# Kernel tuning notes

Measured on AMD Instinct MI355X. Metric: run time of the kernel, lower is better.

The kernel has to match this reference:

```python
import jax, jax.numpy as jnp
from jax import lax
import numpy as np

D_MODEL = 1024
BATCH = 1
SEQ = 16384
DEPTH = 4
DEC_BATCH = 32
DEC_SEQ = 32
PAST_LEN = 2048

CHUNK = 64
D_FF = 4 * D_MODEL
N_AB_LAYERS = (DEPTH + 1) // 2
N_C_LAYERS = DEPTH // 2
RET_HEADS = 4
RET_DK = D_MODEL // 16
RET_DV = D_MODEL // 8
ROPE_BASE = 10000.0
HG_HEADS = 4
HG_DK = D_MODEL // 8
HG_DV = D_MODEL // 8
AB_IN = 2 * RET_HEADS * RET_DK + 2 * RET_HEADS * RET_DV + 2 * HG_HEADS * HG_DK + 2 * HG_HEADS * HG_DV
AB_OUT = RET_HEADS * RET_DV + HG_HEADS * HG_DV
RW_N = 64
RW_HEADS = D_MODEL // RW_N
RW_DECAY_LORA = 64
RW_AAA_LORA = 64
RW_MV_LORA = 32
RW_GATE_LORA = 160
NORM_EPS = 1e-6
RW_LN_EPS = 64e-5


def _rmsnorm(x, g):
    xf = x.astype(jnp.float32)
    y = xf * lax.rsqrt(jnp.mean(xf * xf, -1, keepdims=True) + NORM_EPS)
    return (y * g.astype(jnp.float32)).astype(x.dtype)


def _head_rms(o):
    return o * lax.rsqrt(jnp.mean(o * o, -1, keepdims=True) + NORM_EPS)


def _rotary(x, pos):
    half = x.shape[-1] // 2
    inv = ROPE_BASE ** (-jnp.arange(half, dtype=jnp.float32) / half)
    ang = pos[:, None] * inv[None, :]
    cos = jnp.cos(ang)[None, :, None, :]
    sin = jnp.sin(ang)[None, :, None, :]
    x1, x2 = x[..., :half], x[..., half:]
    return jnp.concatenate([x1 * cos - x2 * sin, x1 * sin + x2 * cos], -1)


def _chunked_scan(step, s0, *seqs):
    b, t = seqs[0].shape[:2]
    l = min(t, CHUNK)
    n = t // l
    blocks = tuple(jnp.moveaxis(a.reshape((b, n, l) + a.shape[2:]), 1, 0) for a in seqs)
    s, out = lax.scan(lambda s, xs: step(s, *xs), s0, blocks)
    out = jnp.moveaxis(out, 0, 1)
    return out.reshape((b, t) + out.shape[3:]), s


def _retention_step(s, q, k, v):
    l = q.shape[1]
    log_g = jnp.log1p(-jnp.exp2(-5.0 - jnp.arange(RET_HEADS, dtype=jnp.float32)))
    idx = jnp.arange(l, dtype=jnp.float32)
    rel = idx[:, None] - idx[None, :]
    dmat = jnp.exp(jnp.where(rel[None] >= 0, rel[None] * log_g[:, None, None], -jnp.inf))
    scores = jnp.einsum('bihd,bjhd->bhij', q, k) * dmat
    inner = jnp.einsum('bhij,bjhe->bihe', scores, v)
    cross = jnp.einsum('bihd,bhde->bihe', q, s) * jnp.exp((idx[:, None] + 1.0) * log_g[None, :])[None, :, :, None]
    k_dec = k * jnp.exp((l - 1.0 - idx)[:, None] * log_g[None, :])[None, :, :, None]
    s_new = jnp.exp(l * log_g)[None, :, None, None] * s + jnp.einsum('bjhd,bjhe->bhde', k_dec, v)
    return s_new, inner + cross


def _hgrn2_step(s, q, k, v, log_f):
    l = q.shape[1]
    b = jnp.cumsum(log_f, axis=1)
    causal = jnp.tril(jnp.ones((l, l), dtype=bool))
    diff = b[:, :, None] - b[:, None, :]
    decay = jnp.exp(jnp.where(causal[None, :, :, None, None], diff, -jnp.inf))
    attn = jnp.einsum('bihc,bjhc,bijhc->bhij', q, k, decay)
    inner = jnp.einsum('bhij,bjhe->bihe', attn, v)
    cross = jnp.einsum('bihc,bhce->bihe', q * jnp.exp(b), s)
    b_last = b[:, -1:]
    s_new = jnp.exp(b_last[:, 0])[..., None] * s + jnp.einsum('bjhc,bjhe->bhce', k * jnp.exp(b_last - b), v)
    return s_new, inner + cross


def _mix_ab(h, pos, s_ret, s_hg, w_in, lb, hg_g, w_out):
    f32 = jnp.float32
    bsz, t, _ = h.shape
    z = (h @ w_in).astype(f32)
    widths = [RET_HEADS * RET_DK] * 2 + [RET_HEADS * RET_DV] * 2 + [HG_HEADS * HG_DK] * 2 + [HG_HEADS * HG_DV] * 2
    cuts = [int(c) for c in np.cumsum(widths)[:-1]]
    q_a, k_a, v_a, g_a, q_b, f_b, i_b, g_b = jnp.split(z, cuts, axis=-1)
    q = _rotary(q_a.reshape(bsz, t, RET_HEADS, RET_DK), pos) * (RET_DK ** -0.5)
    k = _rotary(k_a.reshape(bsz, t, RET_HEADS, RET_DK), pos)
    v = v_a.reshape(bsz, t, RET_HEADS, RET_DV)
    o_a, s_ret = _chunked_scan(_retention_step, s_ret.astype(f32), q, k, v)
    o_a = _head_rms(o_a).reshape(bsz, t, -1) * jax.nn.silu(g_a)
    lb = lb.reshape(HG_HEADS, HG_DK)
    zf = f_b.reshape(bsz, t, HG_HEADS, HG_DK)
    log_f = jnp.logaddexp(jnp.log(lb), jnp.log1p(-lb) + jax.nn.log_sigmoid(zf))
    k_b = (1.0 - lb) * jax.nn.sigmoid(-zf)
    q_h = jax.nn.silu(q_b).reshape(bsz, t, HG_HEADS, HG_DK)
    v_h = i_b.reshape(bsz, t, HG_HEADS, HG_DV)
    o_b, s_hg = _chunked_scan(_hgrn2_step, s_hg.astype(f32), q_h, k_b, v_h, log_f)
    o_b = (_head_rms(o_b) * hg_g.astype(f32)).reshape(bsz, t, -1) * jax.nn.sigmoid(g_b)
    out = jnp.concatenate([o_a, o_b], -1).astype(h.dtype) @ w_out
    return out, s_ret, s_hg


def _mix_rwkv(h, shift, s_wkv, v_first, vres, mu, w_rkv, w0, w1, w2, a0, a1, a2, g1, g2, k_k, k_a, r_k, ln_g, ln_b, w_out):
    f32 = jnp.float32
    bsz, t, d = h.shape
    prev = jnp.concatenate([shift[:, None].astype(h.dtype), h[:, :-1]], axis=1)
    xx = prev - h
    xr, xw, xk, xv, xa, xg = [h + xx * mu[i] for i in range(6)]
    r = (xr @ w_rkv[0]).astype(f32)
    k = (xk @ w_rkv[1]).astype(f32)
    v = (xv @ w_rkv[2]).astype(f32)
    if vres is None:
        v_first = v
    else:
        v0, v1, v2 = vres
        v = v + (v_first - v) * jax.nn.sigmoid((v0 + (xv @ v1) @ v2).astype(f32))
    w = -jax.nn.softplus(-(w0 + jnp.tanh(xw @ w1) @ w2).astype(f32)) - 0.5
    decay = jnp.exp(-jnp.exp(w))
    a = jax.nn.sigmoid((a0 + (xa @ a1) @ a2).astype(f32))
    g = jax.nn.sigmoid(xg @ g1) @ g2
    heads = lambda u: u.reshape(bsz, t, RW_HEADS, RW_N)
    kk = heads(k * k_k)
    kk = kk / jnp.maximum(jnp.sqrt(jnp.sum(kk * kk, -1, keepdims=True)), 1e-12)
    k_h = heads(k * (1.0 + (a - 1.0) * k_a))
    r_h, v_h, w_h, a_h = heads(r), heads(v), heads(decay), heads(a)

    def step(s, inp):
        r_t, w_t, k_t, v_t, kk_t, a_t = inp
        sa = jnp.einsum('bhij,bhj->bhi', s, -kk_t)
        s = s * w_t[:, :, None, :] + sa[..., None] * (kk_t * a_t)[:, :, None, :] + v_t[..., None] * k_t[:, :, None, :]
        return s, jnp.einsum('bhij,bhj->bhi', s, r_t)

    tm = lambda u: jnp.moveaxis(u, 1, 0)
    s_wkv, y = lax.scan(step, s_wkv.astype(f32), tuple(tm(u) for u in (r_h, w_h, k_h, v_h, kk, a_h)))
    y = tm(y)
    mean = jnp.mean(y, -1, keepdims=True)
    var = jnp.mean(jnp.square(y - mean), -1, keepdims=True)
    y = ((y - mean) * lax.rsqrt(var + RW_LN_EPS)).reshape(bsz, t, d) * ln_g + ln_b
    y = y + (jnp.sum(r_h * k_h * r_k, -1, keepdims=True) * v_h).reshape(bsz, t, d)
    out = (y * g).astype(h.dtype) @ w_out
    return out, s_wkv, h[:, -1], v_first


def _trunk(x, c, pos, s_ret, s_hg, s_wkv, s_shift, W):
    lb_all = jnp.cumsum(jax.nn.softmax(W['hg_lb'].astype(jnp.float32), axis=0), axis=0)
    lb_all = lb_all - lb_all[:1]
    cond = jax.nn.silu(c)
    new_ret, new_hg, new_wkv, new_shift = [], [], [], []
    v_first = None
    for layer in range(DEPTH):
        mod = cond @ W['mod_w'][layer] + W['mod_b'][layer]
        sh1, sc1, gt1, sh2, sc2, gt2 = [u[:, None] for u in jnp.split(mod, 6, axis=-1)]
        hmix = _rmsnorm(x, W['norm_mix_g'][layer]) * (1.0 + sc1) + sh1
        m = layer // 2
        if layer % 2 == 0:
            out, r_s, h_s = _mix_ab(hmix, pos, s_ret[m], s_hg[m], W['ab_w_in'][m], lb_all[m], W['hg_norm_g'][m], W['ab_w_out'][m])
            new_ret.append(r_s)
            new_hg.append(h_s)
        else:
            vres = None if m == 0 else (W['rw_v0'][m - 1], W['rw_v1'][m - 1], W['rw_v2'][m - 1])
            out, w_s, sh_s, v_first = _mix_rwkv(hmix, s_shift[m], s_wkv[m], v_first, vres, W['rw_mu'][m], W['rw_w_rkv'][m], W['rw_w0'][m], W['rw_w1'][m], W['rw_w2'][m], W['rw_a0'][m], W['rw_a1'][m], W['rw_a2'][m], W['rw_g1'][m], W['rw_g2'][m], W['rw_k_k'][m], W['rw_k_a'][m], W['rw_r_k'][m], W['rw_ln_g'][m], W['rw_ln_b'][m], W['rw_w_out'][m])
            new_wkv.append(w_s)
            new_shift.append(sh_s)
        x = x + gt1 * out
        hmlp = _rmsnorm(x, W['norm_mlp_g'][layer]) * (1.0 + sc2) + sh2
        x = x + gt2 * (jnp.square(jax.nn.relu(hmlp @ W['mlp_w1'][layer])) @ W['mlp_w2'][layer])
    y = _rmsnorm(x, W['final_g'])
    return (y, jnp.stack(new_ret).astype(s_ret.dtype), jnp.stack(new_hg).astype(s_hg.dtype),
            jnp.stack(new_wkv).astype(s_wkv.dtype), jnp.stack(new_shift).astype(s_shift.dtype))


def setup_inputs(seed: int = 0) -> dict:
    key = jax.random.key(seed)
    ks = iter(jax.random.split(key, 64))
    f32 = jnp.float32

    def nrm(shape, scale):
        return scale * jax.random.normal(next(ks), shape, f32)

    def uni(shape, lo, hi):
        return jax.random.uniform(next(ks), shape, f32, lo, hi)

    d = D_MODEL
    return {
        'x_prompt': nrm((BATCH, SEQ, d), 1.0),
        'x_sample': nrm((DEC_BATCH, DEC_SEQ, d), 1.0),
        'state_ret': nrm((N_AB_LAYERS, DEC_BATCH, RET_HEADS, RET_DK, RET_DV), 0.5),
        'state_hgrn': nrm((N_AB_LAYERS, DEC_BATCH, HG_HEADS, HG_DK, HG_DV), 0.5),
        'state_wkv': nrm((N_C_LAYERS, DEC_BATCH, RW_HEADS, RW_N, RW_N), 0.3),
        'state_shift': nrm((N_C_LAYERS, DEC_BATCH, d), 1.0),
        'c_prompt': nrm((BATCH, d), 1.0),
        'c_sample': nrm((DEC_BATCH, d), 1.0),
        'mod_w': nrm((DEPTH, d, 6 * d), 0.5 * d ** -0.5),
        'mod_b': nrm((DEPTH, 6 * d), 0.02),
        'norm_mix_g': 1.0 + nrm((DEPTH, d), 0.05),
        'norm_mlp_g': 1.0 + nrm((DEPTH, d), 0.05),
        'final_g': 1.0 + nrm((d,), 0.05),
        'mlp_w1': nrm((DEPTH, d, D_FF), d ** -0.5),
        'mlp_w2': nrm((DEPTH, D_FF, d), D_FF ** -0.5),
        'ab_w_in': nrm((N_AB_LAYERS, d, AB_IN), d ** -0.5),
# ... rest of the reference not shown
```

## Files before the change

### kernel.hip

```cpp
#include <hip/hip_runtime.h>
#include <cstdio>
#include <cstdint>

#define LAS __attribute__((address_space(3)))
#define GAS __attribute__((address_space(1)))
typedef unsigned short bf16_t;
typedef short bf16x8 __attribute__((ext_vector_type(8)));
typedef float f32x4 __attribute__((ext_vector_type(4)));
typedef float f32x2 __attribute__((ext_vector_type(2)));
typedef unsigned u32x4 __attribute__((ext_vector_type(4)));
typedef unsigned u32x2 __attribute__((ext_vector_type(2)));

#ifndef LOCAL_SKIP
#define LOCAL_SKIP 0
#endif
constexpr int D = 1024, MP = 16384, MS = 1024, M = MP + MS, NSEQ = 33, DFF = 4096, ABIN = 3584;
constexpr int NCHUNK = 288;
constexpr int SLOT_E = 4 * 8192 + 4 * 16384;
constexpr float NORM_EPS = 1e-6f, RW_LN_EPS = 64e-5f;

constexpr size_t MiB = 1u << 20;
constexpr size_t WS_CTL = 0, WS_MOD = 1 * MiB, ZERO_BYTES = 65536;
constexpr size_t WS_ROPE = 5 * MiB;
constexpr size_t WS_ARENA = 10 * MiB;
constexpr size_t AR_W1 = 0, AR_W2 = 8 * MiB, AR_WIN = 16 * MiB, AR_WOUT = 23 * MiB, AR_WC1 = 16 * MiB, AR_WC2 = 32 * MiB, AR_WO = 34 * MiB;
constexpr size_t WS_VFIRST = 46 * MiB;
constexpr size_t WS_XN0 = 80 * MiB, WS_XN = WS_XN0 + 2048;
constexpr size_t WS_PREVS = 115 * MiB;
constexpr size_t WS_R1 = 118 * MiB;
constexpr size_t WS_Z = WS_R1, WS_STATE = WS_R1 + 120 * MiB, WS_DEC = WS_R1 + 174 * MiB;
constexpr size_t WS_H = WS_R1;
constexpr size_t WS_RKV = WS_R1, WS_LO = WS_R1 + 102 * MiB, WS_WLOG = WS_R1 + 136 * MiB, WS_G = WS_R1 + 170 * MiB;
constexpr size_t WS_TST = WS_R1 + 102 * MiB;
constexpr size_t WS_REC = WS_R1 + 204 * MiB, WS_BON = WS_R1 + 269 * MiB;
constexpr int REC_B = 16640;
constexpr size_t WS_PART = WS_R1 + 136 * MiB;
constexpr size_t WS_END = WS_R1 + 271 * MiB;

__device__ const double ROPE_REV[32] = {0.15915494309189535, 0.11934937021124886, 0.089499401608891013, 0.067115083005227255, 0.050329212104487035, 0.037741584717419771, 0.028302195830623399, 0.02122365276477766, 0.015915494309189534, 0.011934937021124886, 0.0089499401608891024, 0.0067115083005227253, 0.0050329212104487037, 0.0037741584717419772, 0.0028302195830623399, 0.0021223652764777662, 0.0015915494309189536, 0.0011934937021124885, 0.00089499401608891024, 0.0006711508300522726, 0.00050329212104487033, 0.00037741584717419774, 0.00028302195830623395, 0.00021223652764777661, 0.00015915494309189535, 0.00011934937021124886, 8.9499401608891018e-05, 6.7115083005227254e-05, 5.0329212104487035e-05, 3.7741584717419777e-05, 2.8302195830623396e-05, 2.1223652764777659e-05};

__device__ __forceinline__ unsigned f2bf(float f) { unsigned u = __builtin_bit_cast(unsigned, f); return (u + 0x7fffu + ((u >> 16) & 1u)) >> 16; }
typedef __bf16 bf16x2_t __attribute__((ext_vector_type(2)));
__device__ __forceinline__ unsigned pk2(float lo, float hi) { const f32x2 v = {lo, hi}; const bf16x2_t b = __builtin_convertvector(v, bf16x2_t); return __builtin_bit_cast(unsigned, b); }
__device__ __forceinline__ float bf2f(unsigned short b) { return __builtin_bit_cast(float, (unsigned)b << 16); }
__device__ __forceinline__ float bflo(unsigned w) { return __builtin_bit_cast(float, w << 16); }
__device__ __forceinline__ float bfhi(unsigned w) { return __builtin_bit_cast(float, w & 0xffff0000u); }
__device__ __forceinline__ float sigmoidf_(float x) { return 1.f / (1.f + __expf(-x)); }
__device__ __forceinline__ float siluf_(float x) { return x / (1.f + __expf(-x)); }
__device__ __forceinline__ float wave_sum(float v) {
#pragma unroll
    for (int o = 1; o < 64; o <<= 1) v += __shfl_xor(v, o);
    return v;
}
__device__ __forceinline__ int otid() { int t = threadIdx.x; asm volatile("" : "+v"(t)); return t; }
__device__ __forceinline__ int seq_of_row(int r) { return r < MP ? 0 : 1 + ((r - MP) >> 5); }
#define LDS_WAIT() asm volatile("s_waitcnt lgkmcnt(0)" ::: "memory")
#define VM_WAIT() asm volatile("s_waitcnt vmcnt(0)" ::: "memory")

// ... 233 lines not shown
#pragma unroll
                            for (int q = 0; q < 4; ++q) o[q] = 1.f / (1.f + __expf(-(b[q] + a[q])));
                            u32x2 w; w.x = cvt_pk_bf16(o[0], o[1]); w.y = cvt_pk_bf16(o[2], o[3]); *(u32x2*)(Aout + r * D + c) = w; }
                        else if constexpr (GRP == 2) { const f32x4 b = *(const f32x4*)(v0 + c); const u32x2 vv = *(const u32x2*)(RKV + r * 3072 + 2048 + c), ff = *(const u32x2*)(vf + r * D + c);
                            f32x4 v4, f4; v4[0] = bflo(vv.x); v4[1] = bfhi(vv.x); v4[2] = bflo(vv.y); v4[3] = bfhi(vv.y); f4[0] = bflo(ff.x); f4[1] = bfhi(ff.x); f4[2] = bflo(ff.y); f4[3] = bfhi(ff.y);
#pragma unroll
                            for (int q = 0; q < 4; ++q) { const float gte = 1.f / (1.f + __expf(-(b[q] + a[q]))); o[q] = v4[q] + (f4[q] - v4[q]) * gte; }
                            u32x2 w; w.x = cvt_pk_bf16(o[0], o[1]); w.y = cvt_pk_bf16(o[2], o[3]); *(u32x2*)(RKV + r * 3072 + 2048 + c) = w; }
                        else { u32x2 w; w.x = cvt_pk_bf16(a[0], a[1]); w.y = cvt_pk_bf16(a[2], a[3]); *(u32x2*)(G + r * D + c) = w; } }
                asm volatile("" ::: "memory"); }
    }
    __device__ __forceinline__ void operator()(const f32x4 (&acc)[2][2][4][2], const Unit& u, int wr, int wc, int fr, int fq) const {
        const int grp = u.pn >> 2;
        if (grp == 0) run<0>(acc, u, wr, wc, fr, fq);
        else if (grp == 1) run<1>(acc, u, wr, wc, fr, fq);
        else if (grp == 2) { if (vf != nullptr) run<2>(acc, u, wr, wc, fr, fq); }
        else run<3>(acc, u, wr, wc, fr, fq);
    }
};
struct SplitOrder {
    int c, splitk;
    __device__ bool next(int i, Unit& u) const { if (i != 0 || c >= 16 * splitk) return false; const int t = c / splitk; u.pm = 64 + (t >> 2); u.pn = t & 3; u.ks = c % splitk; return true; }
};
struct EpiPartial {
    static constexpr bool PERM = false;
    float* PART; int splitk;
    __device__ __forceinline__ void operator()(const f32x4 (&acc)[2][2][4][2], const Unit& u, int wr, int wc, int fr, int fq) const {
        float* base = PART + ((size_t)(((u.pm - 64) * 4 + u.pn) * splitk + u.ks) << 16) + wc * 32 + 4 * fq;
#pragma unroll
        for (int ai = 0; ai < 2; ++ai)
#pragma unroll
            for (int m = 0; m < 4; ++m) { float* rp = base + (ai * HALF + wr * 64 + m * 16 + fr) * 256;
#pragma unroll
                for (int bj = 0; bj < 2; ++bj)
#pragma unroll
                    for (int n = 0; n < 2; ++n) *(f32x4*)(rp + bj * HALF + n * 16) = acc[ai][bj][m][n]; }
    }
};
template <bool PERM_> struct EpiNull {
    static constexpr bool PERM = PERM_;
    __device__ __forceinline__ void operator()(const f32x4 (&acc)[2][2][4][2], const Unit&, int, int, int, int) const {
#pragma unroll
        for (int a = 0; a < 2; ++a)
#pragma unroll
            for (int b = 0; b < 2; ++b)
#pragma unroll
// ... 87 lines not shown
#pragma unroll
    for (int j = 0; j < 4; ++j) { const int n = (lane >> 3) + 8 * j; const LAS float* s = scr + (8 * c) * 33 + n;
        u32x4 o; o.x = pk2(s[0 * 33], s[1 * 33]); o.y = pk2(s[2 * 33], s[3 * 33]); o.z = pk2(s[4 * 33], s[5 * 33]); o.w = pk2(s[6 * 33], s[7 * 33]);
        *(u32x4*)(WT + (size_t)(row_off + n0 + n) * ldt + col_off + k0 + 8 * c) = o; }
    LDS_WAIT(); asm volatile("" ::: "memory");
}
__device__ __forceinline__ void convert_layer_weights(Frame& F, int layer) {
    const int tid = otid(); const int lane = tid & 63; (void)lane;
    LAS float* scr = (LAS float*)(F.lds + F.wave * 16384);
    const int gw = F.vcu * NWAVES + F.wave, NGW = F.G * NWAVES;
    unsigned char* ar = F.ws + WS_ARENA;
    const int m = layer >> 1;
    constexpr int I_1 = (D / 64) * (DFF / 32), I_2 = (DFF / 64) * (D / 32);
    const float* w1 = F.in[I_W1] + (size_t)layer * D * DFF; const float* w2 = F.in[I_W2] + (size_t)layer * DFF * D;
    if ((layer & 1) == 0) {
        constexpr int I_IN = (D / 64) * (ABIN / 32), I_OUT = (D / 64) * (D / 32), NI = I_1 + I_2 + I_IN + I_OUT;
        const float* win = F.in[I_ABWIN] + (size_t)m * D * ABIN; const float* wout = F.in[I_ABWOUT] + (size_t)m * D * D;
        for (int it = gw; it < NI; it += NGW) { int r = it;
            if (r < I_1) { transpose_item(w1, DFF, (bf16_t*)(ar + AR_W1), D, 0, 0, nullptr, 0, scr, r, lane); continue; } r -= I_1;
            if (r < I_2) { transpose_item(w2, D, (bf16_t*)(ar + AR_W2), DFF, 0, 0, nullptr, 0, scr, r, lane); continue; } r -= I_2;
            if (r < I_IN) { transpose_item(win, ABIN, (bf16_t*)(ar + AR_WIN), D, 0, 0, nullptr, 0, scr, r, lane); continue; } r -= I_IN;
            transpose_item(wout, D, (bf16_t*)(ar + AR_WOUT), D, 0, 0, nullptr, 0, scr, r, lane); }
    } else {
        constexpr int I_P = (D / 64) * (D / 32), NI = I_1 + I_2 + 7 * I_P;
        const float* mu = F.in[I_MU] + (size_t)m * 6 * D; const float* wrkv = F.in[I_WRKV] + (size_t)m * 3 * D * D; const float* wo = F.in[I_RWOUT] + (size_t)m * D * D;
        bf16_t* wc1 = (bf16_t*)(ar + AR_WC1);
        for (int it = gw; it < NI; it += NGW) { int r = it;
            if (r < I_1) { transpose_item(w1, DFF, (bf16_t*)(ar + AR_W1), D, 0, 0, nullptr, 0, scr, r, lane); continue; } r -= I_1;
            if (r < I_2) { transpose_item(w2, D, (bf16_t*)(ar + AR_W2), DFF, 0, 0, nullptr, 0, scr, r, lane); continue; } r -= I_2;
            if (r < 6 * I_P) { const int p = r / (2 * I_P), hf = (r / I_P) & 1, mi = (p == 0) ? 0 : (p == 1 ? 2 : 3);
                transpose_item(wrkv + (size_t)p * D * D, D, wc1, 2048, p * D, hf * D, mu + mi * D, 1 + hf, scr, r % I_P, lane); continue; } r -= 6 * I_P;
            transpose_item(wo, D, (bf16_t*)(ar + AR_WO), D, 0, 0, nullptr, 0, scr, r, lane); }
        const int gt = F.vcu * NT + tid, NG = F.G * NT;
        const float* lw1 = F.in[I_RW1] + (size_t)m * D * 64; const float* la1 = F.in[I_RA1] + (size_t)m * D * 64; const float* lv1 = F.in[I_RV1]; const float* lg1 = F.in[I_RG1] + (size_t)m * D * 160;
        for (int idx = gt; idx < 512 * 2048; idx += NG) { const int n = idx >> 11, k = idx & 2047, kk = k & 1023, nn = n & 255;
            const float* src = nullptr; int ns = 0, mi = 0, nc = 0;
            if (n < 256) { if (nn < 64) { src = lw1; ns = 64; mi = 1; nc = nn; } else if (nn < 128) { src = la1; ns = 64; mi = 4; nc = nn - 64; } else if (nn < 160 && m == 1) { src = lv1; ns = 32; mi = 3; nc = nn - 128; } }
            else if (nn < 160) { src = lg1; ns = 160; mi = 5; nc = nn; }
            float v = 0.f; if (src) { const float muv = mu[mi * D + kk]; v = src[(size_t)kk * ns + nc] * (k < 1024 ? 1.f - muv : muv); }
            wc1[(size_t)(3072 + n) * 2048 + k] = (bf16_t)f2bf(v); }
        bf16_t* wc2 = (bf16_t*)(ar + AR_WC2);
        const float* lw2 = F.in[I_RW2] + (size_t)m * 64 * D; const float* la2 = F.in[I_RA2] + (size_t)m * 64 * D; const float* lv2 = F.in[I_RV2]; const float* lg2 = F.in[I_RG2] + (size_t)m * 160 * D;
        for (int idx = gt; idx < 4096 * 256; idx += NG) { const int k = idx >> 12, n = idx & 4095, g = n >> 10, nn = n & 1023;
            const float* src = (g == 0) ? lw2 : (g == 1) ? la2 : (g == 2) ? lv2 : lg2; const int ks = (g == 0 || g == 1) ? 64 : (g == 2 ? 32 : 160);
            float v = 0.f; if (k < ks && !(g == 2 && m == 0)) v = src[(size_t)k * D + nn];
            wc2[(size_t)n * 256 + k] = (bf16_t)f2bf(v); }
    }
}

__device__ __forceinline__ void mod_phase(Frame& F) {
    const int tid = otid(); const int lane = tid & 63;
    const float* __restrict__ SC = (const float*)(F.ws + WS_MOD + 3584 * 1024);
    float* MOD = (float*)(F.ws + WS_MOD);
    LAS float* red = (LAS float*)F.lds;
// ... 9 lines not shown
#pragma unroll
        for (int s = 0; s < NSEQ; ++s) red[(F.wave * NSEQ + s) * 64 + lane] = acc[s];
        __syncthreads();
        for (int i = tid; i < NSEQ * 64; i += NT) { const int s = i >> 6, c = i & 63; float t = F.in[I_MODB][l * 6144 + (task % 96) * 64 + c];
#pragma unroll
            for (int q = 0; q < 8; ++q) t += red[(q * NSEQ + s) * 64 + c];
            MOD[((size_t)l * NSEQ + s) * 6144 + (task % 96) * 64 + c] = t; }
    }
    __syncthreads();
}

__device__ __forceinline__ void prologue(Frame& F) {
    const int tid = otid(); const int lane = tid & 63; (void)lane;
    const int gt = F.vcu * NT + tid, NG = F.G * NT;
    { f32x2* tab = (f32x2*)(F.ws + WS_ROPE);
      for (int i = gt; i < 16384 * 32; i += NG) { const int p = i >> 5, d = i & 31; double rev = (double)p * ROPE_REV[d]; rev -= floor(rev); const float fr = (float)rev;
          tab[i] = (f32x2){__builtin_amdgcn_cosf(fr), __builtin_amdgcn_sinf(fr)}; } }
    { unsigned* z = (unsigned*)(F.ws + WS_XN0); for (int i = gt; i < 512; i += NG) z[i] = 0u; }
    { float* SC = (float*)(F.ws + WS_MOD + 3584 * 1024);
      for (int i = gt; i < NSEQ * D; i += NG) { const int s = i >> 10, k = i & 1023; const float c = (s == 0) ? F.in[I_CP][k] : F.in[I_CS][(size_t)(s - 1) * D + k]; SC[i] = siluf_(c); } }
    convert_layer_weights(F, 0);
}

template <int MODE> __device__ __forceinline__ void norm_row(Frame& F, int layer, int r, f32x4 (&v)[4], const float* MOD, const float* gvec, int lane) {
    const int m = layer >> 1; const int shoff = (MODE == 2) ? 3072 : 0, scoff = (MODE == 2) ? 4096 : 1024;
    bf16_t* XN = (bf16_t*)(F.ws + WS_XN); bf16_t* PREVS = (bf16_t*)(F.ws + WS_PREVS);
    float* xrow = F.out + (size_t)r * D; float s2 = 0.f;
#pragma unroll
    for (int j = 0; j < 4; ++j) s2 += (v[j].x * v[j].x + v[j].y * v[j].y) + (v[j].z * v[j].z + v[j].w * v[j].w);
    const float rstd = 1.f / sqrtf(wave_sum(s2) * (1.f / D) + NORM_EPS);
    const int seq = seq_of_row(r); const float* mp = MOD + (size_t)seq * 6144;
#pragma unroll
    for (int j = 0; j < 4; ++j) { const int c = 4 * lane + 256 * j; const f32x4 g4 = *(const f32x4*)(gvec + c); f32x4 o = v[j] * rstd * g4;
        if (MODE == 3) { *((f32x4*)xrow + lane + 64 * j) = o; continue; }
        const f32x4 sc = *(const f32x4*)(mp + scoff + c), sh = *(const f32x4*)(mp + shoff + c);
        o = o * (1.f + sc) + sh;
        const unsigned long long pk = (unsigned long long)pk2(o.x, o.y) | ((unsigned long long)pk2(o.z, o.w) << 32);
        *(unsigned long long*)(XN + (size_t)r * D + c) = pk;
        if (MODE == 1) {
            if (r >= MP) { const int t = (r - MP) & 31; if (t < 31) *(unsigned long long*)(PREVS + (size_t)(r - MP + 1) * D + c) = pk;
                else *(f32x4*)(F.out + O_SHS + ((size_t)m * 32 + ((r - MP) >> 5)) * D + c) = o;
                if (t == 0) { const f32x4 ss = *(const f32x4*)(F.in[I_SSHIFT] + ((size_t)m * 32 + ((r - MP) >> 5)) * D + c);
                    *(unsigned long long*)(PREVS + (size_t)(r - MP) * D + c) = (unsigned long long)pk2(ss.x, ss.y) | ((unsigned long long)pk2(ss.z, ss.w) << 32); } }
            else if (r == MP - 1) *(f32x4*)(F.out + O_SHP + (size_t)m * D + c) = o;
        } }
}
template <int MODE, int PEND = 0, bool FIRSTP = false, bool FIRSTS = false> __device__ __forceinline__ void norm_pass(Frame& F, int layer, int player = 0, int pgoff = 0) {
    const int tid = otid(); const int lane = tid & 63;
    const int gw = F.vcu * NWAVES + F.wave, NGW = F.G * NWAVES;
    const float* MOD = (const float*)(F.ws + WS_MOD) + (size_t)layer * NSEQ * 6144;
    const float* gvec = (MODE == 3) ? F.in[I_FINALG] : (MODE == 2 ? F.in[I_NMLPG] + layer * D : F.in[I_NMIXG] + layer * D);
    LAS float* xs = (LAS float*)F.lds;
    if constexpr (PEND > 0) {
        __syncthreads();
        const float* gmod = (const float*)(F.ws + WS_MOD) + (size_t)player * NSEQ * 6144 + pgoff;
#pragma unroll
        for (int q = 0; q < 2; ++q) { const int idx = tid + q * NT, rr = idx >> 8, c4 = (idx & 255) * 4; const int r = MP + 4 * F.vcu + rr; if (4 * F.vcu + rr < MS) {
                const int pn = c4 >> 8; const float* pb = (const float*)(F.ws + WS_PART) + ((size_t)((((r >> 8) - 64) * 4 + pn) * PEND) << 16) + (r & 255) * 256 + (c4 & 255);
                f32x4 acc = (f32x4){0.f, 0.f, 0.f, 0.f};
#pragma unroll
                for (int ks = 0; ks < PEND; ++ks) acc += *(const f32x4*)(pb + ((size_t)ks << 16));
                const f32x4 g4 = *(const f32x4*)(gmod + (size_t)seq_of_row(r) * 6144 + c4); f32x4 x4 = FIRSTS ? *(const f32x4*)(F.in[I_XS] + (size_t)(r - MP) * D + c4) : *(const f32x4*)(F.out + (size_t)r * D + c4);
                x4 = x4 + g4 * acc; *(f32x4*)(F.out + (size_t)r * D + c4) = x4; *(LAS f32x4*)(xs + rr * 1024 + c4) = x4; } }
        __syncthreads();
    }
    for (int r = gw; r < MP; r += NGW) {
        const f32x4* xr = (const f32x4*)((FIRSTP ? F.in[I_XP] : F.out) + (size_t)r * D) + lane; f32x4 v[4];
#pragma unroll
        for (int j = 0; j < 4; ++j) v[j] = xr[64 * j];
        norm_row<MODE>(F, layer, r, v, MOD, gvec, lane);
    }
    if (F.wave < 4 && 4 * F.vcu + F.wave < MS) { const int r = MP + 4 * F.vcu + F.wave; f32x4 v[4];
#pragma unroll
        for (int j = 0; j < 4; ++j) { if constexpr (PEND > 0) v[j] = *(const LAS f32x4*)(xs + F.wave * 1024 + 4 * lane + 256 * j); else v[j] = *((const f32x4*)(FIRSTS ? F.in[I_XS] + (size_t)(r - MP) * D : F.out + (size_t)r * D) + lane + 64 * j); }
        norm_row<MODE>(F, layer, r, v, MOD, gvec, lane); }
}

template <int MT, int NTT> __device__ __forceinline__ void wave_mm_nt(f32x4 (&acc)[MT][NTT], const LAS bf16_t* X, int ldx, const LAS bf16_t* Y, int ldy, int K, int fr, int fq) {
    for (int k0 = 0; k0 < K; k0 += 32) {
        bf16x8 xa[MT], yb[NTT];
#pragma unroll
        for (int i = 0; i < MT; ++i) xa[i] = *(const LAS bf16x8*)(X + (16 * i + fr) * ldx + k0 + 8 * fq);
#pragma unroll
        for (int j = 0; j < NTT; ++j) yb[j] = *(const LAS bf16x8*)(Y + (16 * j + fr) * ldy + k0 + 8 * fq);
#pragma unroll
        for (int i = 0; i < MT; ++i)
#pragma unroll
            for (int j = 0; j < NTT; ++j) acc[i][j] = __builtin_amdgcn_mfma_f32_16x16x32_bf16(yb[j], xa[i], acc[i][j], 0, 0, 0);
    }
}

constexpr int LQS = 0, LKS = 18432, LQG = 36864, LVT = 55296, LST = 73728, LPS = 108544, LRED = 117760, LBS = 118784;
__device__ __forceinline__ void chunk_geom(int c, int& r0, int& pos0) { if (c < 256) { r0 = 64 * c; pos0 = 64 * c; } else { r0 = MP + 32 * (c - 256); pos0 = 2048; } }

template <int L, bool HG, bool SUMMARY> __device__ __forceinline__ void ab_load(Frame& F, int layer, int c, int h) {
    const int tid = otid(); const int lane = tid & 63; (void)lane;
    const int m = layer >> 1; int r0, pos0; chunk_geom(c, r0, pos0);
    const bf16_t* Z = (const bf16_t*)(F.ws + WS_Z);
// ... 468 lines not shown

#define GRID_BAR() xcd_barrier(bar)
#ifndef PHASE_MASK
#define PHASE_MASK 0xffffffffu
#endif
#define PH(k) if (PHASE_MASK & (1u << (k)))
#ifndef REP_MASK
#define REP_MASK 0u
#endif
#define REP(k) (((REP_MASK) >> (k)) & 1u)
#ifndef LOCAL_SKIP
#define LOCAL_SKIP 0
#endif
#ifndef EXTRA_BARS
#define EXTRA_BARS 0
#endif
template <int layer> __device__ __forceinline__ void layer_body(Frame& F, const XcdBarrier& bar) {
    unsigned char* ws = F.ws; unsigned char* ar = ws + WS_ARENA;
    bf16_t* XN = (bf16_t*)(ws + WS_XN);
    const float* MOD = (const float*)(ws + WS_MOD);
    constexpr int m = layer >> 1; const float* modl = MOD + (size_t)layer * NSEQ * 6144;
    PH(1) for (int rep = 0; rep <= (int)REP(1); ++rep) if (layer > 0) convert_layer_weights(F, layer);
    if constexpr ((layer & 1) == 0) {
        PH(2) for (int rep = 0; rep <= (int)REP(2); ++rep) { if constexpr (layer == 0) norm_pass<0, 0, true, true>(F, layer); else norm_pass<0, 16>(F, layer, layer - 1, 5120); }
        GRID_BAR();
        PH(3) { using GC = pg8::Geo<D, D, D, 30, 0, 1 << 20, 0>; pg8::Gemm<GC> g{XN, (const bf16_t*)(ar + AR_WIN), nullptr}; pg8::StaticOrder S; S.init(M, ABIN, F.G, (int)blockIdx.x);
          pg8::EpiBf16<0> E{(bf16_t*)(ws + WS_Z), ABIN};
          pg8::gemm_phase<pg8::EpiBf16<0>, pg8::StaticOrder, GC, true, true>(F.lds, g, S, E);
          if (REP(3)) { pg8::EpiNull<true> EN; pg8::gemm_phase<pg8::EpiNull<true>, pg8::StaticOrder, GC, true, true>(F.lds, g, S, EN); } }
        GRID_BAR();
        PH(4) for (int rep = 0; rep <= (int)REP(4); ++rep) for (int u = F.vcu; u < NCHUNK * 8; u += F.G) { const int c = u >> 3, hh = u & 7;
            if (c < 256) { if (hh < 4) ab_summary_unit<64, false>(F, layer, c, hh); else ab_summary_unit<64, true>(F, layer, c, hh - 4); }
            else { if (hh < 4) ab_summary_unit<32, false>(F, layer, c, hh); else ab_summary_unit<32, true>(F, layer, c, hh - 4); } }
        GRID_BAR();
        PH(5) { if (REP(5)) ab_scan<true>(F, layer); ab_scan<false>(F, layer); }
        GRID_BAR();
        PH(6) for (int rep = 0; rep <= (int)REP(6); ++rep) for (int u = F.vcu; u < NCHUNK * 8; u += F.G) { const int c = u >> 3, hh = u & 7;
            if (c < 256) { if (hh < 4) ab_output_unit<64, false>(F, layer, c, hh); else ab_output_unit<64, true>(F, layer, c, hh - 4); }
            else { if (hh < 4) ab_output_unit<32, false>(F, layer, c, hh); else ab_output_unit<32, true>(F, layer, c, hh - 4); } }
        GRID_BAR();
        PH(7) { using GC = pg8::Geo<D, D, D, 30, 0, 1 << 20, 0>; pg8::Gemm<GC> g{XN, (const bf16_t*)(ar + AR_WOUT), nullptr}; pg8::StaticOrder S; S.init(MP, D, F.G, (int)blockIdx.x);
          pg8::EpiRes E{F.out, modl, 2048, (layer == 0) ? F.in[I_XP] : F.out};
          pg8::gemm_phase<pg8::EpiRes, pg8::StaticOrder, GC, true, true>(F.lds, g, S, E);
          if (REP(7)) { pg8::EpiNull<false> EN; pg8::gemm_phase<pg8::EpiNull<false>, pg8::StaticOrder, GC, true, true>(F.lds, g, S, EN); }
          using GC2 = pg8::Geo<D, D, 256, 30, 0, 1 << 20, 0, true>; pg8::Gemm<GC2> g2{XN, (const bf16_t*)(ar + AR_WOUT), nullptr}; pg8::SplitOrder S2{F.vcu, 4};
          pg8::EpiPartial E2{(float*)(ws + WS_PART), 4};
          pg8::gemm_phase<pg8::EpiPartial, pg8::SplitOrder, GC2, true, true>(F.lds, g2, S2, E2); }
        GRID_BAR();
    } else {
        PH(8) for (int rep = 0; rep <= (int)REP(8); ++rep) norm_pass<1, 16>(F, layer, layer - 1, 5120);
        GRID_BAR();
        PH(9) { using GC = pg8::Geo<D, 2048, 2048, 30, 0, 16, -4096>; pg8::Gemm<GC> g{XN, (const bf16_t*)(ar + AR_WC1), (const bf16_t*)(ws + WS_PREVS)}; pg8::StaticOrder S; S.init(M, 3584, F.G, (int)blockIdx.x);
          pg8::EpiRkv E{(bf16_t*)(ws + WS_RKV), (bf16_t*)(ws + WS_LO), (m == 0) ? (bf16_t*)(ws + WS_VFIRST) : nullptr};
          pg8::gemm_phase<pg8::EpiRkv, pg8::StaticOrder, GC, true, true>(F.lds, g, S, E);
          if (REP(9)) { pg8::EpiNull<true> EN; pg8::gemm_phase<pg8::EpiNull<true>, pg8::StaticOrder, GC, true, true>(F.lds, g, S, EN); } }
        GRID_BAR();
        PH(10) { using GC = pg8::Geo<D, 256, 256, 2, 256, 1 << 20, 0>; pg8::Gemm<GC> g{(const bf16_t*)(ws + WS_LO), (const bf16_t*)(ar + AR_WC2), nullptr}; pg8::StaticOrder S; S.init(M, 4096, F.G, (int)blockIdx.x);
          pg8::EpiLora2 E{(bf16_t*)(ws + WS_WLOG), XN, (bf16_t*)(ws + WS_G), (bf16_t*)(ws + WS_RKV), (m == 1) ? (const bf16_t*)(ws + WS_VFIRST) : nullptr,
                          F.in[I_RW0] + m * D, F.in[I_RA0] + m * D, F.in[I_RV0]};
          pg8::gemm_phase<pg8::EpiLora2, pg8::StaticOrder, GC, true, true>(F.lds, g, S, E);
          if (REP(10)) { pg8::EpiNull<false> EN; pg8::gemm_phase<pg8::EpiNull<false>, pg8::StaticOrder, GC, true, true>(F.lds, g, S, EN); } }
        GRID_BAR();
        PH(11) { RawRegs raw; const int tid0 = otid(); int u = F.vcu; if (u < NCHUNK * 16) rwkv_load_raw(F, u, tid0, raw);
          for (; u < NCHUNK * 16; u += F.G) { const int c = u >> 4, hh = u & 15, un = (u + F.G < NCHUNK * 16) ? u + F.G : -1;
              if (c < 256) rwkv_local_unit<64>(F, layer, c, hh, raw, un); else rwkv_local_unit<32>(F, layer, c, hh, raw, un); } }
        GRID_BAR();
        PH(17) { if (REP(17)) rwkv_scan_phase<LOCAL_SKIP>(F, layer); rwkv_scan_phase<0>(F, layer); }
        GRID_BAR();
        PH(18) { if (REP(18)) rwkv_output_phase<true>(F, layer); rwkv_output_phase<false>(F, layer); }
        GRID_BAR();
        PH(12) { using GC = pg8::Geo<3072, D, D, 30, 0, 1 << 20, 0>; pg8::Gemm<GC> g{(const bf16_t*)(ws + WS_RKV), (const bf16_t*)(ar + AR_WO), nullptr}; pg8::StaticOrder S; S.init(MP, D, F.G, (int)blockIdx.x);
          pg8::EpiRes E{F.out, modl, 2048, F.out};
          pg8::gemm_phase<pg8::EpiRes, pg8::StaticOrder, GC, true, true>(F.lds, g, S, E);
          if (REP(12)) { pg8::EpiNull<false> EN; pg8::gemm_phase<pg8::EpiNull<false>, pg8::StaticOrder, GC, true, true>(F.lds, g, S, EN); }
          using GC2 = pg8::Geo<3072, D, 256, 30, 0, 1 << 20, 0, true>; pg8::Gemm<GC2> g2{(const bf16_t*)(ws + WS_RKV), (const bf16_t*)(ar + AR_WO), nullptr}; pg8::SplitOrder S2{F.vcu, 4};
          pg8::EpiPartial E2{(float*)(ws + WS_PART), 4};
          pg8::gemm_phase<pg8::EpiPartial, pg8::SplitOrder, GC2, true, true>(F.lds, g2, S2, E2); }
        GRID_BAR();
    }
    PH(13) for (int rep = 0; rep <= (int)REP(13); ++rep) norm_pass<2, 4, false, (layer == 0)>(F, layer, layer, 2048);
    GRID_BAR();
    PH(14) { using GC = pg8::Geo<D, D, D, 30, 0, 1 << 20, 0>; pg8::Gemm<GC> g{XN, (const bf16_t*)(ar + AR_W1), nullptr}; pg8::StaticOrder S; S.init(M, DFF, F.G, (int)blockIdx.x);
      pg8::EpiBf16<1> E{(bf16_t*)(ws + WS_H), DFF};
      pg8::gemm_phase<pg8::EpiBf16<1>, pg8::StaticOrder, GC, true, true>(F.lds, g, S, E);
          if (REP(14)) { pg8::EpiNull<true> EN; pg8::gemm_phase<pg8::EpiNull<true>, pg8::StaticOrder, GC, true, true>(F.lds, g, S, EN); } }
    GRID_BAR();
    PH(15) { using GC = pg8::Geo<DFF, DFF, DFF, 30, 0, 1 << 20, 0>; pg8::Gemm<GC> g{(const bf16_t*)(ws + WS_H), (const bf16_t*)(ar + AR_W2), nullptr}; pg8::StaticOrder S; S.init(MP, D, F.G, (int)blockIdx.x);
      pg8::EpiRes E{F.out, modl, 5120, F.out};
      for (int xb = 0; xb < EXTRA_BARS; ++xb) GRID_BAR();
      pg8::gemm_phase<pg8::EpiRes, pg8::StaticOrder, GC, true, true>(F.lds, g, S, E);
      if (REP(15)) { pg8::EpiNull<false> EN; pg8::gemm_phase<pg8::EpiNull<false>, pg8::StaticOrder, GC, true, true>(F.lds, g, S, EN); }
      using GC2 = pg8::Geo<DFF, DFF, 256, 30, 0, 1 << 20, 0, true>; pg8::Gemm<GC2> g2{(const bf16_t*)(ws + WS_H), (const bf16_t*)(ar + AR_W2), nullptr}; pg8::SplitOrder S2{F.vcu, 16};
      pg8::EpiPartial E2{(float*)(ws + WS_PART), 16};
      pg8::gemm_phase<pg8::EpiPartial, pg8::SplitOrder, GC2, true, true>(F.lds, g2, S2, E2); }
    GRID_BAR();
}

__global__ void __launch_bounds__(NT, 2) fwd_kernel(Args args) {
    extern __shared__ __attribute__((aligned(16))) unsigned char lds[];
    Frame F;
    F.lds = (LAS unsigned char*)lds; F.MISC = (volatile LAS unsigned*)(F.lds + MISC_OFF);
    F.wave = __builtin_amdgcn_readfirstlane(threadIdx.x >> 6);
    F.G = gridDim.x; { const int bx = blockIdx.x; F.vcu = (F.G % 8 == 0) ? (bx % 8) * (F.G / 8) + bx / 8 : bx; }
    F.in = args.in; F.out = args.out; F.ws = args.ws;
    for (int u = threadIdx.x; u < (LDS_BYTES - LDSCTL_OFF) / 4; u += NT) ((LAS unsigned*)(F.lds + LDSCTL_OFF))[u] = 0u;
    __syncthreads();
    XcdBarrier bar = xcd_barrier_post((unsigned*)(F.ws + WS_CTL) + CW_BAR, F.MISC + 8);
    PH(0) prologue(F);
    GRID_BAR();
    PH(0) mod_phase(F);
    GRID_BAR();
    layer_body<0>(F, bar); layer_body<1>(F, bar); layer_body<2>(F, bar); layer_body<3>(F, bar);
    PH(16) norm_pass<3, 16>(F, 0, 3, 5120);
}

extern "C" void kernel_launch(void* const* d_in, const int* in_sizes, int n_in, void* d_out, int out_size, void* d_ws, size_t ws_size, hipStream_t stream) {
    static int grid = 0;
    if (grid == 0) {
        if (n_in != 38 || out_size != 28706816 || ws_size < WS_END) { fprintf(stderr, "kernel_launch: unexpected problem (n_in %d, out %d, ws %zu; need ws >= %zu)\n", n_in, out_size, ws_size, (size_t)WS_END); grid = -1; return; }
        int dev = 0, cus = 0, per_cu = 0;
        if (hipGetDevice(&dev) != hipSuccess || hipDeviceGetAttribute(&cus, hipDeviceAttributeMultiprocessorCount, dev) != hipSuccess) { grid = -1; return; }
        if (hipFuncSetAttribute((const void*)fwd_kernel, hipFuncAttributeMaxDynamicSharedMemorySize, LDS_BYTES) != hipSuccess) { fprintf(stderr, "kernel_launch: hipFuncSetAttribute failed\n"); grid = -1; return; }
        if (hipOccupancyMaxActiveBlocksPerMultiprocessor(&per_cu, (const void*)fwd_kernel, NT, LDS_BYTES) != hipSuccess || per_cu < 1) { fprintf(stderr, "kernel_launch: occupancy query says %d\n", per_cu); per_cu = 1; }
        (void)hipGetLastError();
        grid = cus;
    }
    if (grid < 0) return;
    (void)hipMemsetAsync((char*)d_ws + WS_CTL, 0, ZERO_BYTES, stream);
    Args a{};
    for (int i = 0; i < 38; ++i) a.in[i] = (const float*)d_in[i];
    a.out = (float*)d_out; a.ws = (unsigned char*)d_ws;
    void* kargs[] = {&a};
    hipError_t e = hipLaunchCooperativeKernel((const void*)fwd_kernel, dim3(grid), dim3(NT), kargs, LDS_BYTES, stream);
    if (e != hipSuccess) fprintf(stderr, "kernel_launch: cooperative launch failed: %s (grid %d)\n", hipGetErrorString(e), grid);
}
```

Baseline: 4.308 ms.

## Precompute RWKV token-shift mixes in norm pass and drop mu-folded weight copies

Result: no change. 4.270 ms (-0.9%).

```diff
diff --git a/kernel.hip b/kernel.hip
--- a/kernel.hip
+++ b/kernel.hip
@@ -34,6 +34,7 @@
 constexpr size_t WS_TST = WS_R1 + 102 * MiB;
 constexpr size_t WS_REC = WS_R1 + 204 * MiB, WS_BON = WS_R1 + 269 * MiB;
 constexpr int REC_B = 16640;
+constexpr size_t WS_XMIX = WS_R1 + 168 * MiB;
 constexpr size_t WS_PART = WS_R1 + 136 * MiB;
 constexpr size_t WS_END = WS_R1 + 271 * MiB;
 
@@ -313,6 +314,10 @@
     int c, splitk;
     __device__ bool next(int i, Unit& u) const { if (i != 0 || c >= 16 * splitk) return false; const int t = c / splitk; u.pm = 64 + (t >> 2); u.pn = t & 3; u.ks = c % splitk; return true; }
 };
+struct LoraOrder {
+    int c;
+    __device__ bool next(int i, Unit& u) const { const int idx = c - 48; if (i != 0 || idx < 0 || idx >= 136) return false; u.pm = idx >> 1; u.pn = 12 + (idx & 1); u.ks = 0; return true; }
+};
 struct EpiPartial {
     static constexpr bool PERM = false;
     float* PART; int splitk;
@@ -446,14 +451,14 @@
             if (r < I_IN) { transpose_item(win, ABIN, (bf16_t*)(ar + AR_WIN), D, 0, 0, nullptr, 0, scr, r, lane); continue; } r -= I_IN;
             transpose_item(wout, D, (bf16_t*)(ar + AR_WOUT), D, 0, 0, nullptr, 0, scr, r, lane); }
     } else {
-        constexpr int I_P = (D / 64) * (D / 32), NI = I_1 + I_2 + 7 * I_P;
+        constexpr int I_P = (D / 64) * (D / 32), NI = I_1 + I_2 + 4 * I_P;
         const float* mu = F.in[I_MU] + (size_t)m * 6 * D; const float* wrkv = F.in[I_WRKV] + (size_t)m * 3 * D * D; const float* wo = F.in[I_RWOUT] + (size_t)m * D * D;
         bf16_t* wc1 = (bf16_t*)(ar + AR_WC1);
         for (int it = gw; it < NI; it += NGW) { int r = it;
             if (r < I_1) { transpose_item(w1, DFF, (bf16_t*)(ar + AR_W1), D, 0, 0, nullptr, 0, scr, r, lane); continue; } r -= I_1;
             if (r < I_2) { transpose_item(w2, D, (bf16_t*)(ar + AR_W2), DFF, 0, 0, nullptr, 0, scr, r, lane); continue; } r -= I_2;
-            if (r < 6 * I_P) { const int p = r / (2 * I_P), hf = (r / I_P) & 1, mi = (p == 0) ? 0 : (p == 1 ? 2 : 3);
-                transpose_item(wrkv + (size_t)p * D * D, D, wc1, 2048, p * D, hf * D, mu + mi * D, 1 + hf, scr, r % I_P, lane); continue; } r -= 6 * I_P;
+            if (r < 3 * I_P) { const int p = r / I_P;
+                transpose_item(wrkv + (size_t)p * D * D, D, wc1, 2048, p * D, 0, nullptr, 0, scr, r % I_P, lane); continue; } r -= 3 * I_P;
             transpose_item(wo, D, (bf16_t*)(ar + AR_WO), D, 0, 0, nullptr, 0, scr, r, lane); }
         const int gt = F.vcu * NT + tid, NG = F.G * NT;
         const float* lw1 = F.in[I_RW1] + (size_t)m * D * 64; const float* la1 = F.in[I_RA1] + (size_t)m * D * 64; const float* lv1 = F.in[I_RV1]; const float* lg1 = F.in[I_RG1] + (size_t)m * D * 160;
@@ -509,7 +514,7 @@
     convert_layer_weights(F, 0);
 }
 
-template <int MODE> __device__ __forceinline__ void norm_row(Frame& F, int layer, int r, f32x4 (&v)[4], const float* MOD, const float* gvec, int lane) {
+template <int MODE> __device__ __forceinline__ void norm_row(Frame& F, int layer, int r, f32x4 (&v)[4], const float* MOD, const float* gvec, int lane, f32x4 (&ho)[4]) {
     const int m = layer >> 1; const int shoff = (MODE == 2) ? 3072 : 0, scoff = (MODE == 2) ? 4096 : 1024;
     bf16_t* XN = (bf16_t*)(F.ws + WS_XN); bf16_t* PREVS = (bf16_t*)(F.ws + WS_PREVS);
     float* xrow = F.out + (size_t)r * D; float s2 = 0.f;
@@ -521,7 +526,7 @@
     for (int j = 0; j < 4; ++j) { const int c = 4 * lane + 256 * j; const f32x4 g4 = *(const f32x4*)(gvec + c); f32x4 o = v[j] * rstd * g4;
         if (MODE == 3) { *((f32x4*)xrow + lane + 64 * j) = o; continue; }
         const f32x4 sc = *(const f32x4*)(mp + scoff + c), sh = *(const f32x4*)(mp + shoff + c);
-        o = o * (1.f + sc) + sh;
+        o = o * (1.f + sc) + sh; ho[j] = o;
         const unsigned long long pk = (unsigned long long)pk2(o.x, o.y) | ((unsigned long long)pk2(o.z, o.w) << 32);
         *(unsigned long long*)(XN + (size_t)r * D + c) = pk;
         if (MODE == 1) {
@@ -532,17 +537,60 @@
             else if (r == MP - 1) *(f32x4*)(F.out + O_SHP + (size_t)m * D + c) = o;
         } }
 }
+__device__ __forceinline__ void hmix_calc(const float* mp, const float* gvec, const f32x4 (&v)[4], int lane, f32x4 (&h)[4]) {
+    float s2 = 0.f;
+#pragma unroll
+    for (int j = 0; j < 4; ++j) s2 += (v[j].x * v[j].x + v[j].y * v[j].y) + (v[j].z * v[j].z + v[j].w * v[j].w);
+    const float rstd = 1.f / sqrtf(wave_sum(s2) * (1.f / D) + NORM_EPS);
+#pragma unroll
+    for (int j = 0; j < 4; ++j) { const int c = 4 * lane + 256 * j; const f32x4 g4 = *(const f32x4*)(gvec + c), sc = *(const f32x4*)(mp + 1024 + c), sh = *(const f32x4*)(mp + c); h[j] = v[j] * rstd * g4 * (1.f + sc) + sh; }
+}
+__device__ __forceinline__ void write_mixes(Frame& F, int m, int r, const f32x4 (&h)[4], const f32x4 (&p)[4], int lane) {
+    bf16_t* XM = (bf16_t*)(F.ws + WS_XMIX); const float* mu = F.in[I_MU] + (size_t)m * 6 * D;
+#pragma unroll
+    for (int j = 0; j < 4; ++j) { const int c = 4 * lane + 256 * j; const f32x4 d = p[j] - h[j];
+#pragma unroll
+        for (int q = 0; q < 3; ++q) { const f32x4 mv = *(const f32x4*)(mu + (q == 0 ? 0 : (q == 1 ? 2 : 3)) * D + c); const f32x4 x = h[j] + d * mv;
+            *(unsigned long long*)(XM + ((size_t)q * M + r) * D + c) = (unsigned long long)pk2(x.x, x.y) | ((unsigned long long)pk2(x.z, x.w) << 32); } }
+}
 template <int MODE, int PEND = 0, bool FIRSTP = false, bool FIRSTS = false> __device__ __forceinline__ void norm_pass(Frame& F, int layer, int player = 0, int pgoff = 0) {
     const int tid = otid(); const int lane = tid & 63;
     const int gw = F.vcu * NWAVES + F.wave, NGW = F.G * NWAVES;
     const float* MOD = (const float*)(F.ws + WS_MOD) + (size_t)layer * NSEQ * 6144;
     const float* gvec = (MODE == 3) ? F.in[I_FINALG] : (MODE == 2 ? F.in[I_NMLPG] + layer * D : F.in[I_NMIXG] + layer * D);
     LAS float* xs = (LAS float*)F.lds;
-    if constexpr (PEND > 0) {
+    const int m = layer >> 1; const int r0s = MP + 4 * F.vcu;
+    const float* gmod = (const float*)(F.ws + WS_MOD) + (size_t)player * NSEQ * 6144 + pgoff;
+    if constexpr (MODE == 1) {
+        static_assert(PEND > 0, "the RWKV mix norm always follows an MLP-down GEMM");
+        if (F.vcu < 32) { const int sq = F.vcu, rbase = MP + 32 * sq; const float* mp = MOD + (size_t)(1 + sq) * 6144;
+            __syncthreads();
+#pragma unroll 2
+            for (int q = 0; q < 16; ++q) { const int idx = tid + q * NT, rr = idx >> 8, c4 = (idx & 255) * 4; const int r = rbase + rr;
+                const int pn = c4 >> 8; const float* pb = (const float*)(F.ws + WS_PART) + ((size_t)((((r >> 8) - 64) * 4 + pn) * PEND) << 16) + (r & 255) * 256 + (c4 & 255);
+                f32x4 acc = (f32x4){0.f, 0.f, 0.f, 0.f};
+#pragma unroll
+                for (int ks = 0; ks < PEND; ++ks) acc += *(const f32x4*)(pb + ((size_t)ks << 16));
+                const f32x4 g4 = *(const f32x4*)(gmod + (size_t)(1 + sq) * 6144 + c4); f32x4 x4 = *(const f32x4*)(F.out + (size_t)r * D + c4);
+                x4 = x4 + g4 * acc; *(f32x4*)(F.out + (size_t)r * D + c4) = x4; *(LAS f32x4*)(xs + rr * 1024 + c4) = x4; }
+            __syncthreads();
+            for (int rr = F.wave; rr < 32; rr += NWAVES) { const int r = rbase + rr; f32x4 v[4], ho[4], hp[4];
+#pragma unroll
+                for (int j = 0; j < 4; ++j) v[j] = *(const LAS f32x4*)(xs + rr * 1024 + 4 * lane + 256 * j);
+                norm_row<MODE>(F, layer, r, v, MOD, gvec, lane, ho);
+                if (rr == 0) {
+#pragma unroll
+                    for (int j = 0; j < 4; ++j) hp[j] = *((const f32x4*)(F.in[I_SSHIFT] + ((size_t)m * 32 + sq) * D) + lane + 64 * j);
+                } else { f32x4 pv[4];
+#pragma unroll
+                    for (int j = 0; j < 4; ++j) pv[j] = *(const LAS f32x4*)(xs + (rr - 1) * 1024 + 4 * lane + 256 * j);
+                    hmix_calc(mp, gvec, pv, lane, hp); }
+                write_mixes(F, m, r, ho, hp, lane); }
+            __syncthreads(); }
+    } else if constexpr (PEND > 0) {
         __syncthreads();
-        const float* gmod = (const float*)(F.ws + WS_MOD) + (size_t)player * NSEQ * 6144 + pgoff;
-#pragma unroll
-        for (int q = 0; q < 2; ++q) { const int idx = tid + q * NT, rr = idx >> 8, c4 = (idx & 255) * 4; const int r = MP + 4 * F.vcu + rr; if (4 * F.vcu + rr < MS) {
+#pragma unroll
+        for (int q = 0; q < 2; ++q) { const int idx = tid + q * NT, rr = idx >> 8, c4 = (idx & 255) * 4; const int r = r0s + rr; if (4 * F.vcu + rr < MS) {
                 const int pn = c4 >> 8; const float* pb = (const float*)(F.ws + WS_PART) + ((size_t)((((r >> 8) - 64) * 4 + pn) * PEND) << 16) + (r & 255) * 256 + (c4 & 255);
                 f32x4 acc = (f32x4){0.f, 0.f, 0.f, 0.f};
 #pragma unroll
@@ -552,15 +600,24 @@
         __syncthreads();
     }
     for (int r = gw; r < MP; r += NGW) {
-        const f32x4* xr = (const f32x4*)((FIRSTP ? F.in[I_XP] : F.out) + (size_t)r * D) + lane; f32x4 v[4];
+        const f32x4* xr = (const f32x4*)((FIRSTP ? F.in[I_XP] : F.out) + (size_t)r * D) + lane; f32x4 v[4], ho[4];
 #pragma unroll
         for (int j = 0; j < 4; ++j) v[j] = xr[64 * j];
-        norm_row<MODE>(F, layer, r, v, MOD, gvec, lane);
-    }
-    if (F.wave < 4 && 4 * F.vcu + F.wave < MS) { const int r = MP + 4 * F.vcu + F.wave; f32x4 v[4];
-#pragma unroll
-        for (int j = 0; j < 4; ++j) { if constexpr (PEND > 0) v[j] = *(const LAS f32x4*)(xs + F.wave * 1024 + 4 * lane + 256 * j); else v[j] = *((const f32x4*)(FIRSTS ? F.in[I_XS] + (size_t)(r - MP) * D : F.out + (size_t)r * D) + lane + 64 * j); }
-        norm_row<MODE>(F, layer, r, v, MOD, gvec, lane); }
+        if constexpr (MODE == 1) { f32x4 pv[4], hp[4];
+#pragma unroll
+            for (int j = 0; j < 4; ++j) pv[j] = (r > 0) ? *((const f32x4*)(F.out + (size_t)(r - 1) * D) + lane + 64 * j) : (f32x4){0.f, 0.f, 0.f, 0.f};
+            norm_row<MODE>(F, layer, r, v, MOD, gvec, lane, ho);
+            if (r > 0) hmix_calc(MOD, gvec, pv, lane, hp); else {
+#pragma unroll
+                for (int j = 0; j < 4; ++j) hp[j] = (f32x4){0.f, 0.f, 0.f, 0.f}; }
+            write_mixes(F, m, r, ho, hp, lane);
+        } else norm_row<MODE>(F, layer, r, v, MOD, gvec, lane, ho);
+    }
+    if constexpr (MODE != 1) {
+        if (F.wave < 4 && 4 * F.vcu + F.wave < MS) { const int r = r0s + F.wave; f32x4 v[4], ho[4];
+#pragma unroll
+            for (int j = 0; j < 4; ++j) { if constexpr (PEND > 0) v[j] = *(const LAS f32x4*)(xs + F.wave * 1024 + 4 * lane + 256 * j); else v[j] = *((const f32x4*)(FIRSTS ? F.in[I_XS] + (size_t)(r - MP) * D : F.out + (size_t)r * D) + lane + 64 * j); }
+            norm_row<MODE>(F, layer, r, v, MOD, gvec, lane, ho); } }
 }
 
 template <int MT, int NTT> __device__ __forceinline__ void wave_mm_nt(f32x4 (&acc)[MT][NTT], const LAS bf16_t* X, int ldx, const LAS bf16_t* Y, int ldy, int K, int fr, int fq) {
@@ -1075,7 +1132,7 @@
     constexpr int m = layer >> 1; const float* modl = MOD + (size_t)layer * NSEQ * 6144;
     PH(1) for (int rep = 0; rep <= (int)REP(1); ++rep) if (layer > 0) convert_layer_weights(F, layer);
     if constexpr ((layer & 1) == 0) {
-        PH(2) for (int rep = 0; rep <= (int)REP(2); ++rep) { if constexpr (layer == 0) norm_pass<0, 0, true, true>(F, layer); else norm_pass<0, 16>(F, layer, layer - 1, 5120); }
+        PH(2) for (int rep = 0; rep <= (int)REP(2); ++rep) { if constexpr (layer == 0) norm_pass<0, 0, true, true>(F, layer); else norm_pass<0, 8>(F, layer, layer - 1, 5120); }
         GRID_BAR();
         PH(3) { using GC = pg8::Geo<D, D, D, 30, 0, 1 << 20, 0>; pg8::Gemm<GC> g{XN, (const bf16_t*)(ar + AR_WIN), nullptr}; pg8::StaticOrder S; S.init(M, ABIN, F.G, (int)blockIdx.x);
           pg8::EpiBf16<0> E{(bf16_t*)(ws + WS_Z), ABIN};
@@ -1101,12 +1158,14 @@
           pg8::gemm_phase<pg8::EpiPartial, pg8::SplitOrder, GC2, true, true>(F.lds, g2, S2, E2); }
         GRID_BAR();
     } else {
-        PH(8) for (int rep = 0; rep <= (int)REP(8); ++rep) norm_pass<1, 16>(F, layer, layer - 1, 5120);
+        PH(8) for (int rep = 0; rep <= (int)REP(8); ++rep) norm_pass<1, 8>(F, layer, layer - 1, 5120);
         GRID_BAR();
-        PH(9) { using GC = pg8::Geo<D, 2048, 2048, 30, 0, 16, -4096>; pg8::Gemm<GC> g{XN, (const bf16_t*)(ar + AR_WC1), (const bf16_t*)(ws + WS_PREVS)}; pg8::StaticOrder S; S.init(M, 3584, F.G, (int)blockIdx.x);
+        PH(9) { using GCr = pg8::Geo<D, 2048, D, 2, M * D, 1 << 20, 0>; pg8::Gemm<GCr> gr{(const bf16_t*)(ws + WS_XMIX), (const bf16_t*)(ar + AR_WC1), nullptr}; pg8::StaticOrder Sr; Sr.init(M, 3072, F.G, (int)blockIdx.x);
           pg8::EpiRkv E{(bf16_t*)(ws + WS_RKV), (bf16_t*)(ws + WS_LO), (m == 0) ? (bf16_t*)(ws + WS_VFIRST) : nullptr};
-          pg8::gemm_phase<pg8::EpiRkv, pg8::StaticOrder, GC, true, true>(F.lds, g, S, E);
-          if (REP(9)) { pg8::EpiNull<true> EN; pg8::gemm_phase<pg8::EpiNull<true>, pg8::StaticOrder, GC, true, true>(F.lds, g, S, EN); } }
+          pg8::gemm_phase<pg8::EpiRkv, pg8::StaticOrder, GCr, true, true>(F.lds, gr, Sr, E);
+          if (REP(9)) { pg8::EpiNull<true> EN; pg8::gemm_phase<pg8::EpiNull<true>, pg8::StaticOrder, GCr, true, true>(F.lds, gr, Sr, EN); }
+          using GC = pg8::Geo<D, 2048, 2048, 30, 0, 16, -4096>; pg8::Gemm<GC> g{XN, (const bf16_t*)(ar + AR_WC1), (const bf16_t*)(ws + WS_PREVS)}; pg8::LoraOrder Sl{(int)blockIdx.x};
+          pg8::gemm_phase<pg8::EpiRkv, pg8::LoraOrder, GC, true, true>(F.lds, g, Sl, E); }
         GRID_BAR();
         PH(10) { using GC = pg8::Geo<D, 256, 256, 2, 256, 1 << 20, 0>; pg8::Gemm<GC> g{(const bf16_t*)(ws + WS_LO), (const bf16_t*)(ar + AR_WC2), nullptr}; pg8::StaticOrder S; S.init(M, 4096, F.G, (int)blockIdx.x);
           pg8::EpiLora2 E{(bf16_t*)(ws + WS_WLOG), XN, (bf16_t*)(ws + WS_G), (bf16_t*)(ws + WS_RKV), (m == 1) ? (const bf16_t*)(ws + WS_VFIRST) : nullptr,
@@ -1143,8 +1202,8 @@
       for (int xb = 0; xb < EXTRA_BARS; ++xb) GRID_BAR();
       pg8::gemm_phase<pg8::EpiRes, pg8::StaticOrder, GC, true, true>(F.lds, g, S, E);
       if (REP(15)) { pg8::EpiNull<false> EN; pg8::gemm_phase<pg8::EpiNull<false>, pg8::StaticOrder, GC, true, true>(F.lds, g, S, EN); }
-      using GC2 = pg8::Geo<DFF, DFF, 256, 30, 0, 1 << 20, 0, true>; pg8::Gemm<GC2> g2{(const bf16_t*)(ws + WS_H), (const bf16_t*)(ar + AR_W2), nullptr}; pg8::SplitOrder S2{F.vcu, 16};
-      pg8::EpiPartial E2{(float*)(ws + WS_PART), 16};
+      using GC2 = pg8::Geo<DFF, DFF, 512, 30, 0, 1 << 20, 0, true>; pg8::Gemm<GC2> g2{(const bf16_t*)(ws + WS_H), (const bf16_t*)(ar + AR_W2), nullptr}; pg8::SplitOrder S2{F.vcu, 8};
+      pg8::EpiPartial E2{(float*)(ws + WS_PART), 8};
       pg8::gemm_phase<pg8::EpiPartial, pg8::SplitOrder, GC2, true, true>(F.lds, g2, S2, E2); }
     GRID_BAR();
 }
@@ -1164,7 +1223,7 @@
     PH(0) mod_phase(F);
     GRID_BAR();
     layer_body<0>(F, bar); layer_body<1>(F, bar); layer_body<2>(F, bar); layer_body<3>(F, bar);
-    PH(16) norm_pass<3, 16>(F, 0, 3, 5120);
+    PH(16) norm_pass<3, 8>(F, 0, 3, 5120);
 }
 
 extern "C" void kernel_launch(void* const* d_in, const int* in_sizes, int n_in, void* d_out, int out_size, void* d_ws, size_t ws_size, hipStream_t stream) {
```
